# Optimization experiments

Measured on AMD Instinct MI355X. Metric: run time of the kernel, lower is better.

Reference implementation:

```python
import math
import jax
import jax.numpy as jnp
from jax import lax


D_MODEL = 1024
BATCH = 2
SEQ = 16384
DEPTH = 4

GRID_W = 64
CTX_LEN = 256
N_MIXERS = 3
D_FF = 4 * D_MODEL
NORM_EPS = 1e-6

DN_K_HEADS = 8
DN_V_HEADS = 16
DN_HEAD_K = 128
DN_HEAD_V = 128
DN_GROUP = DN_V_HEADS // DN_K_HEADS
DN_K_DIM = DN_K_HEADS * DN_HEAD_K
DN_V_DIM = DN_V_HEADS * DN_HEAD_V
DN_QKV_DIM = 2 * DN_K_DIM + DN_V_DIM
DN_IN_DIM = DN_QKV_DIM + DN_V_DIM + 4 * DN_V_HEADS
SHORT_CONV = 5
DN_CHUNK = 64

GLA_HEADS = 4
GLA_K_DIM = D_MODEL // 2
GLA_V_DIM = D_MODEL
GLA_HEAD_K = GLA_K_DIM // GLA_HEADS
GLA_HEAD_V = GLA_V_DIM // GLA_HEADS
GLA_GATE_RANK = 16
GLA_GATE_NORMALIZER = 16.0
GLA_IN_DIM = 2 * GLA_K_DIM + 2 * GLA_V_DIM + 2 * GLA_GATE_RANK
GLA_CHUNK = 64

ATTN_Q_HEADS = 8
ATTN_KV_HEADS = 2
ATTN_HEAD_DIM = 128
ATTN_GROUP = ATTN_Q_HEADS // ATTN_KV_HEADS
ATTN_Q_DIM = ATTN_Q_HEADS * ATTN_HEAD_DIM
ATTN_KV_DIM = ATTN_KV_HEADS * ATTN_HEAD_DIM
ATTN_IN_DIM = ATTN_Q_DIM + 2 * ATTN_KV_DIM
Q_BLOCK = 128
ROPE_THETA = 10000.0


F32 = jnp.float32


def rms_norm(x, g):
    xf = x.astype(F32)
    y = xf * lax.rsqrt(jnp.mean(xf * xf, axis=-1, keepdims=True) + NORM_EPS)
    return (y * g.astype(F32)).astype(x.dtype)


def l2_normalize(x):
    xf = x.astype(F32)
    return xf * lax.rsqrt(jnp.sum(xf * xf, axis=-1, keepdims=True) + NORM_EPS)


def modulate(h, shift, scale):
    return h * (1.0 + scale) + shift


def squared_relu_ffn(h, w1, w2):
    return jnp.square(jax.nn.relu(h @ w1)) @ w2


def short_conv(u, w):
    n = u.shape[1]
    pad = SHORT_CONV // 2
    up = jnp.pad(u, ((0, 0), (pad, pad), (0, 0)))
    out = up[:, 0:n] * w[:, 0]
    for tap in range(1, SHORT_CONV):
        out = out + up[:, tap:tap + n] * w[:, tap]
    return out


def to_chunks(t, chunk):
    b, h, n = t.shape[:3]
    t = t.reshape((b, h, n // chunk, chunk) + t.shape[3:])
    return jnp.moveaxis(t, 2, 0)


def from_chunks(t):
    t = jnp.moveaxis(t, 0, 2)
    b, h, nc, chunk = t.shape[:4]
    return t.reshape((b, h, nc * chunk) + t.shape[4:])


def time_flip(t):
    return jnp.flip(t, axis=2)


def identity(t):
    return t


def axial_rope_tables(n_rows):
    row = jnp.repeat(jnp.arange(n_rows), GRID_W).astype(F32)
    col = jnp.tile(jnp.arange(GRID_W), n_rows).astype(F32)
    axis_dim = ATTN_HEAD_DIM // 2
    inv_freq = jnp.power(ROPE_THETA, -jnp.arange(0, axis_dim, 2, dtype=F32) / axis_dim)
    ang_row = row[:, None] * inv_freq
    ang_col = col[:, None] * inv_freq
    return jnp.cos(ang_row), jnp.sin(ang_row), jnp.cos(ang_col), jnp.sin(ang_col)


def rotate_pairs(x, cos, sin):
    x1, x2 = jnp.split(x, 2, axis=-1)
    cs, sn = cos[:, None, :], sin[:, None, :]
    return jnp.concatenate([x1 * cs - x2 * sn, x1 * sn + x2 * cs], axis=-1)


def apply_axial_rope(x, tables):
    cos_r, sin_r, cos_c, sin_c = tables
    xf = x.astype(F32)
    half = ATTN_HEAD_DIM // 2
    y = jnp.concatenate([rotate_pairs(xf[..., :half], cos_r, sin_r),
                         rotate_pairs(xf[..., half:], cos_c, sin_c)], axis=-1)
    return y.astype(x.dtype)


def gated_delta_rule(q, k, v, g, beta, state):
    c = DN_CHUNK
    tri = jnp.tril(jnp.ones((c, c), dtype=bool))
    strict = jnp.tril(jnp.ones((c, c), dtype=bool), -1)
    eye = jnp.eye(c, dtype=F32)

    def step(s, xs):
        qc, kc, vc, gc, bc = xs
        qc = jnp.repeat(qc, DN_GROUP, axis=1)
        kc = jnp.repeat(kc, DN_GROUP, axis=1)
        gcum = jnp.cumsum(gc, axis=-1)
        decay = jnp.exp(jnp.where(tri, gcum[..., :, None] - gcum[..., None, :], -jnp.inf))
        kk = jnp.einsum('bhid,bhjd->bhij', kc, kc)
        m = jnp.where(strict, bc[..., :, None] * kk * decay, 0.0)
        rhs = jnp.concatenate([vc * bc[..., None], kc * (bc * jnp.exp(gcum))[..., None]], axis=-1)
        sol = lax.linalg.triangular_solve(eye + m, rhs, left_side=True, lower=True, unit_diagonal=True)
        u, w = sol[..., :DN_HEAD_V], sol[..., DN_HEAD_V:]
        v_new = u - jnp.einsum('bhid,bhdv->bhiv', w, s)
        a_qk = jnp.einsum('bhid,bhjd->bhij', qc, kc) * decay
        o = (jnp.einsum('bhid,bhdv->bhiv', qc * jnp.exp(gcum)[..., None], s)
             + jnp.einsum('bhij,bhjv->bhiv', a_qk, v_new))
        tail = jnp.exp(gcum[..., -1:] - gcum)
        s = (s * jnp.exp(gcum[..., -1])[..., None, None]
             + jnp.einsum('bhjd,bhjv->bhdv', kc * tail[..., None], v_new))
        return s, o

    xs = (to_chunks(q, c), to_chunks(k, c), to_chunks(v, c), to_chunks(g, c), to_chunks(beta, c))
    state, o = lax.scan(step, state, xs)
    return from_chunks(o), state


def gla_rule(q, k, v, gk, state):
    c = GLA_CHUNK
    tri = jnp.tril(jnp.ones((c, c), dtype=bool))[:, :, None]

    def step(s, xs):
        qc, kc, vc, gc = xs
        bcum = jnp.cumsum(gc, axis=-2)
        rel = jnp.exp(jnp.where(tri, bcum[..., :, None, :] - bcum[..., None, :, :], -jnp.inf))
        a_qk = jnp.einsum('bhid,bhjd,bhijd->bhij', qc, kc, rel)
        o = (jnp.einsum('bhij,bhjv->bhiv', a_qk, vc)
             + jnp.einsum('bhid,bhdv->bhiv', qc * jnp.exp(bcum), s))
        last = bcum[..., -1:, :]
        s = (s * jnp.exp(last[..., 0, :])[..., None]
             + jnp.einsum('bhjd,bhjv->bhdv', kc * jnp.exp(last - bcum), vc))
        return s, o

    xs = (to_chunks(q, c), to_chunks(k, c), to_chunks(v, c), to_chunks(gk, c))
    state, o = lax.scan(step, state, xs)
    return from_chunks(o), state


def deltanet_mixer(hx, hc, w_in, conv_w, a_log, dt_bias, norm_g, w_out, with_ctx_out):
    def project(h):
        bsz, n, _ = h.shape
        p = h @ w_in
        qkv = jax.nn.silu(short_conv(p[..., :DN_QKV_DIM], conv_w))
        z = p[..., DN_QKV_DIM:DN_QKV_DIM + DN_V_DIM]
        ab = p[..., DN_QKV_DIM + DN_V_DIM:].astype(F32)
        q = l2_normalize(qkv[..., :DN_K_DIM].reshape(bsz, n, DN_K_HEADS, DN_HEAD_K)) * DN_HEAD_K ** -0.5
        k = l2_normalize(qkv[..., DN_K_DIM:2 * DN_K_DIM].reshape(bsz, n, DN_K_HEADS, DN_HEAD_K))
        v = qkv[..., 2 * DN_K_DIM:].reshape(bsz, n, DN_V_HEADS, DN_HEAD_V).astype(F32)
        a = ab[..., :2 * DN_V_HEADS].reshape(bsz, n, 2, DN_V_HEADS)
        b = ab[..., 2 * DN_V_HEADS:].reshape(bsz, n, 2, DN_V_HEADS)
        g = -jnp.exp(a_log.astype(F32)) * jax.nn.softplus(a + dt_bias.astype(F32))
        beta = jax.nn.sigmoid(b)
        return (jnp.swapaxes(q, 1, 2), jnp.swapaxes(k, 1, 2), jnp.swapaxes(v, 1, 2),
                jnp.moveaxis(g, 1, -1), jnp.moveaxis(beta, 1, -1), z)

    qx, kx, vx, gx, bx, zx = project(hx)
    qc, kc, vc, gc, bc, zc = project(hc)
    bsz = hx.shape[0]
    out_x, out_c = [], []
    for d in range(2):
        flip = time_flip if d == 1 else identity
        state0 = jnp.zeros((bsz, DN_V_HEADS, DN_HEAD_K, DN_HEAD_V), F32)
        oc, state_c = gated_delta_rule(flip(qc), flip(kc), flip(vc), flip(gc[:, d]), flip(bc[:, d]), state0)
        ox, _ = gated_delta_rule(flip(qx), flip(kx), flip(vx), flip(gx[:, d]), flip(bx[:, d]), state_c)
        out_x.append(flip(ox))
        out_c.append(flip(oc))

    def readout(o, z):
        bsz_, n = z.shape[:2]
        o = rms_norm(jnp.swapaxes(o, 1, 2), norm_g)
        o = o * jax.nn.silu(z.reshape(bsz_, n, DN_V_HEADS, DN_HEAD_V).astype(F32))
        return o.reshape(bsz_, n, DN_V_DIM).astype(z.dtype) @ w_out

    yx = readout(out_x[0] + out_x[1], zx)
    yc = readout(out_c[0] + out_c[1], zc) if with_ctx_out else None
    return yx, yc


def gla_mixer(hx, hc, w_in, gate_w2, gate_b2, norm_g, w_out, with_ctx_out):
    def project(h):
        bsz, n, _ = h.shape
        p = h @ w_in
        q = p[..., :GLA_K_DIM].reshape(bsz, n, GLA_HEADS, GLA_HEAD_K).astype(F32) * GLA_HEAD_K ** -0.5
        k = p[..., GLA_K_DIM:2 * GLA_K_DIM].reshape(bsz, n, GLA_HEADS, GLA_HEAD_K).astype(F32)
        v = p[..., 2 * GLA_K_DIM:2 * GLA_K_DIM + GLA_V_DIM].reshape(bsz, n, GLA_HEADS, GLA_HEAD_V).astype(F32)
        gate = p[..., 2 * GLA_K_DIM + GLA_V_DIM:2 * GLA_K_DIM + 2 * GLA_V_DIM]
        low = p[..., 2 * GLA_K_DIM + 2 * GLA_V_DIM:].reshape(bsz, n, 2, GLA_GATE_RANK)
        logits = jnp.einsum('btdr,drk->btdk', low, gate_w2) + gate_b2
        gk = jax.nn.log_sigmoid(logits.astype(F32)) / GLA_GATE_NORMALIZER
        gk = gk.reshape(bsz, n, 2, GLA_HEADS, GLA_HEAD_K).transpose(0, 2, 3, 1, 4)
        return jnp.swapaxes(q, 1, 2), jnp.swapaxes(k, 1, 2), jnp.swapaxes(v, 1, 2), gk, gate

    qx, kx, vx, gx, zx = project(hx)
    qc, kc, vc, gc, zc = project(hc)
    bsz = hx.shape[0]
    out_x, out_c = [], []
    for d in range(2):
        flip = time_flip if d == 1 else identity
        state0 = jnp.zeros((bsz, GLA_HEADS, GLA_HEAD_K, GLA_HEAD_V), F32)
        oc, state_c = gla_rule(flip(qc), flip(kc), flip(vc), flip(gc[:, d]), state0)
        ox, _ = gla_rule(flip(qx), flip(kx), flip(vx), flip(gx[:, d]), state_c)
        out_x.append(flip(ox))
        out_c.append(flip(oc))

    def readout(o, z):
        bsz_, n = z.shape[:2]
        o = rms_norm(jnp.swapaxes(o, 1, 2), norm_g)
        o = o * jax.nn.silu(z.reshape(bsz_, n, GLA_HEADS, GLA_HEAD_V).astype(F32))
        return o.reshape(bsz_, n, GLA_V_DIM).astype(z.dtype) @ w_out

    yx = readout(out_x[0] + out_x[1], zx)
    yc = readout(out_c[0] + out_c[1], zc) if with_ctx_out else None
    return yx, yc


def attention_mixer(hx, hc, w_in, q_norm_g, k_norm_g, w_out, rope, with_ctx_out):
    def project(h):
        bsz, n, _ = h.shape
# ... rest of the reference not shown
```

## Files before the change

### kernel.hip

```cpp
#include <hip/hip_runtime.h>
#include <hip/hip_bf16.h>
#include <hip/hip_cooperative_groups.h>
#include <cstdio>
#include <cstdint>
namespace cg = cooperative_groups;
__device__ __forceinline__ int opaque_tid() { int t = threadIdx.x; asm volatile("" : "+v"(t)); return t; }
namespace pg8 {
#define PG8_LAS __attribute__((address_space(3)))
typedef unsigned short bf16_t;
typedef short bf16x8 __attribute__((ext_vector_type(8)));
typedef float f32x4 __attribute__((ext_vector_type(4)));
typedef unsigned u32x4 __attribute__((ext_vector_type(4)));
constexpr int BM = 256, BK = 64, HALF = 128, HTB = HALF * BK * 2  , STAGE_BYTES = 8 * HTB, NXCD = 8, WGM = 8;

__host__ __device__ __forceinline__ int lds_byte(int r, int c) { const int st = (r >> 4) * 2 + (c >> 5), rr = r & 15, cc = c & 31, ob = rr * 64 + cc * 2; return st * 1024 + (ob ^ (((ob >> 9) & 1) << 5)); }
__host__ __device__ __forceinline__ void stage_rc(int b, int& R, int& C) { const int st = b / 1024, sb = b % 1024, swz = sb ^ (((sb >> 9) & 1) << 5); R = (st >> 1) * 16 + swz / 64; C = (st & 1) * 32 + (swz % 64) / 2; }
__host__ __device__ __forceinline__ int perm32(int rho) { const int n = rho >> 4, i = rho & 15; return 8 * (i >> 2) + 4 * n + (i & 3); }

struct Unit { int pm, pn; };
struct Gemm { const bf16_t* A; const bf16_t* Bt; int M, N, K; };

struct StaticOrder {
    int nM, nN, nwg, G, c;
    __host__ __device__ void init(int M, int N, int G_, int c_) { nM = M / BM; nN = N / BM; nwg = nM * nN; G = G_; c = c_; }
// ... 276 lines not shown
#undef PK
}
__device__ __forceinline__ void pv_d0(f32x16* o, int vb, bf16x8 pa0, bf16x8 pa1, bf16x8 pa2, bf16x8 pa3) {
  pv_one<0>(o[0], vb, pa0, pa1, pa2, pa3); pv_one<1>(o[1], vb, pa0, pa1, pa2, pa3); pv_one<2>(o[2], vb, pa0, pa1, pa2, pa3); pv_one<3>(o[3], vb, pa0, pa1, pa2, pa3);
}

template <typename TQ>
__device__ __forceinline__ void attn_dense_body(const TQ* __restrict__ Qb, const bf16* __restrict__ Kh, const bf16* __restrict__ Vh,
                                                bf16* __restrict__ Ob, int seq, char* lds) {
  using St = Stage<bf16>; using SQ = Stage<TQ>;
  const int tid = opaque_tid(), wid = tid >> 6, lane = tid & 63, r32 = lane & 31, hi = lane >> 5;
  bf16* V_lds = (bf16*)lds; bf16* K_lds = (bf16*)(lds + 2 * SHM_V);
  float* ws = (float*)(lds + 2 * SHM_V + 2 * SHM_K) + wid * 64; float* li_l = ws; float* al_l = ws + 32;
  float m_reg = -1e30f, l_reg = 0; f32x16 o[4] = {}; bf16x8 qr[8];
  const TQ* Qw = Qb + (long)(wid * QBLK + r32) * LDQ + hi * 8;
#pragma unroll
  for (int d0 = 0; d0 < 8; ++d0) qr[d0] = SQ::tobf(SQ::ld8(Qw + d0 * 16));
  const int sr = tid >> 4, sc = (tid & 15) * 8, vst0 = v_st(sr, sc), vst1 = v_st(32 + sr, sc);
  const int vb0 = (int)(uintptr_t)V_lds + v_rd_base(lane);
  struct { typename St::T vs0, vs1, ks0, ks1; } sr_[SDEPTH];
#define SLOAD(i, k0) do { sr_[i].vs0 = St::ld8(&Vh[(long)((k0) + sr) * LDK + sc]); sr_[i].vs1 = St::ld8(&Vh[(long)((k0) + 32 + sr) * LDK + sc]); \
    sr_[i].ks0 = St::ld8(&Kh[(long)((k0) + sr) * LDK + sc]); sr_[i].ks1 = St::ld8(&Kh[(long)((k0) + 32 + sr) * LDK + sc]); } while (0)
#define SWRITE(b, i) do { *(bf16x8*)((char*)V_lds + (b) * SHM_V + vst0) = St::tobf(sr_[i].vs0);          \
    *(bf16x8*)((char*)V_lds + (b) * SHM_V + vst1) = St::tobf(sr_[i].vs1); int kc = sc * 2;               \
    *(bf16x8*)((char*)K_lds + (b) * SHM_K + KSWZ(sr, kc)) = St::tobf(sr_[i].ks0);                       \
    *(bf16x8*)((char*)K_lds + (b) * SHM_K + KSWZ(32 + sr, kc)) = St::tobf(sr_[i].ks1); } while (0)
#define SWAIT() do { if constexpr (SDEPTH == 2) asm volatile("s_waitcnt vmcnt(4)" ::: "memory"); else asm volatile("s_waitcnt vmcnt(0)" ::: "memory"); } while (0)
#define RESC(a) do { if (__any((a) < 1.f)) { if (hi == 0) al_l[r32] = (a); asm volatile("s_waitcnt lgkmcnt(0)" ::: "memory"); \
    for (int d = 0; d < 4; ++d) for (int r = 0; r < 16; ++r) o[d][r] *= al_l[crow(r, hi)]; } } while (0)
  f32x16 pA0, pA1, pB0, pB1; float mnA, mnB, alA, alB; bf16x8 pa0, pa1, pa2, pa3; const int NT = seq / KVBLK;
  constexpr int SE = 0, SO = SDEPTH - 1;
  SLOAD(SE, 0); asm volatile("s_waitcnt vmcnt(0)" ::: "memory"); SWRITE(0, SE); __syncthreads();
  qkt(pA0, pA1, K_lds, qr, r32, hi); partialSM(pA0, pA1, m_reg, mnA, alA);
  SLOAD(SO, KVBLK); if constexpr (SDEPTH == 2) { if (2 < NT) SLOAD(SE, 2 * KVBLK); }
  SWAIT(); SWRITE(1, SO); __syncthreads();
  for (int j = 1; j + 1 < NT; j += 2) {
    SBAR(); qkt(pB0, pB1, (bf16*)((char*)K_lds + SHM_K), qr, r32, hi);
    finishSM(pA0, pA1, alA, l_reg, pa0, pa1, pa2, pa3); SBAR();
    SLOAD(SO, (j + SDEPTH) * KVBLK); SBAR();
    pv_d0(o, vb0, pa0, pa1, pa2, pa3); partialSM(pB0, pB1, m_reg, mnB, alB);
    __syncthreads(); SWAIT(); SWRITE(0, SE);
    RESC(alB); __syncthreads();
    SBAR(); qkt(pA0, pA1, K_lds, qr, r32, hi);
    finishSM(pB0, pB1, alB, l_reg, pa0, pa1, pa2, pa3); SBAR();
    if (SDEPTH == 1 || j + 3 < NT) SLOAD(SE, (j + 1 + SDEPTH) * KVBLK); SBAR();
    pv_d0(o, vb0 + (int)SHM_V, pa0, pa1, pa2, pa3); partialSM(pA0, pA1, m_reg, mnA, alA);
    __syncthreads(); SWAIT(); SWRITE(1, SO);
    RESC(alA); __syncthreads();
  }
  SBAR(); qkt(pB0, pB1, (bf16*)((char*)K_lds + SHM_K), qr, r32, hi);
  finishSM(pA0, pA1, alA, l_reg, pa0, pa1, pa2, pa3); SBAR();
  pv_d0(o, vb0, pa0, pa1, pa2, pa3); partialSM(pB0, pB1, m_reg, mnB, alB);
  __syncthreads(); RESC(alB);
  finishSM(pB0, pB1, alB, l_reg, pa0, pa1, pa2, pa3); SBAR();
  pv_d0(o, vb0 + (int)SHM_V, pa0, pa1, pa2, pa3);
  if (hi == 0) li_l[r32] = l_reg; asm volatile("s_waitcnt lgkmcnt(0)" ::: "memory");
  float rli[16];
#pragma unroll
  for (int r = 0; r < 16; ++r) rli[r] = __builtin_amdgcn_rcpf(li_l[crow(r, hi)]);
  bf16* Ow = Ob + (long)(wid * QBLK) * LDO;
#pragma unroll
  for (int r = 0; r < 16; ++r) { int orow = crow(r, hi);
    for (int d0 = 0; d0 < 4; ++d0) Ow[(long)orow * LDO + d0 * 32 + r32] = __float2bfloat16(o[d0][r] * rli[r]); }
#undef SLOAD
#undef SWRITE
#undef SWAIT
#undef RESC
}

}
#define LAS __attribute__((address_space(3)))
typedef unsigned short bf16_t;
typedef short bf16x8 __attribute__((ext_vector_type(8)));
typedef short s16x4 __attribute__((ext_vector_type(4)));
typedef float f32x4 __attribute__((ext_vector_type(4)));
typedef float f32x16 __attribute__((ext_vector_type(16)));
typedef unsigned u32x4 __attribute__((ext_vector_type(4)));
typedef unsigned u32x2 __attribute__((ext_vector_type(2)));
using pg8::cvtpk_s; using pg8::bf_lo; using pg8::bf_hi; using pg8::silu_f;

constexpr int DM = 1024, SEQ = 16384, CTXL = 256, NLAT = 2 * SEQ, MROWS = NLAT + 2 * CTXL, DFF = 4096;
constexpr float EPS = 1e-6f;
constexpr size_t MiB = 1u << 20;
constexpr size_t WS_MOD = 0, WS_CTX = 1 * MiB, WS_WT = 4 * MiB, WS_H = 41 * MiB, WS_AB = 106 * MiB, WS_RSTD = 115 * MiB, WS_P = 118 * MiB, WS_O = 378 * MiB, WS_END = 508 * MiB;
constexpr size_t WT_A = WS_WT, WT_Z = WS_WT + 9 * MiB, WT_O = WS_WT + 13 * MiB, WT_1 = WS_WT + 17 * MiB, WT_2 = WS_WT + 25 * MiB;
constexpr size_t WS_QM = 313 * MiB, WS_KM = 378 * MiB, WS_OGLA = 443 * MiB, WS_AQ = 41 * MiB, WS_EL = 74 * MiB;
constexpr size_t WS_TP = 4 * MiB, WS_HALO = 378 * MiB;
constexpr size_t WS_QR = 216 * MiB, WS_KR = 281 * MiB, WS_VR = 298 * MiB;
constexpr int SKV = SEQ + CTXL;
constexpr int LDS_BYTES = 155648;
enum { OP_MOD, OP_PREP, OP_GEMM_IN, OP_DNSCAN, OP_DNREDO, OP_GEMM_Z, OP_GEMM_OUT, OP_NORM2, OP_FFN1, OP_FFN2, OP_GLAPREP, OP_GLASCAN, OP_GLAGATE, OP_QKROPE, OP_ATTN, OP_DNHALO, OP_DNCONV, OP_DNT };

struct Args { const float* in[25]; float* out; unsigned char* ws; int ph_lo, ph_hi; };

__device__ __forceinline__ float wave_sum(float v) {
#pragma unroll
    for (int o = 1; o < 64; o <<= 1) v += __shfl_xor(v, o);
    return v;
}
__device__ __forceinline__ float softplus_f(float x) { return x > 20.f ? x : log1pf(__expf(x)); }
__device__ __forceinline__ float logsigmoid_f(float x) { return fminf(x, 0.f) - log1pf(__expf(-fabsf(x))); }
__device__ __forceinline__ bf16_t f2bf(float f) { return (bf16_t)(cvtpk_s(f, 0.f) & 0xffffu); }
__device__ __forceinline__ float bf2f(bf16_t v) { return __builtin_bit_cast(float, (unsigned)v << 16); }

__device__ __forceinline__ void transpose_item(const float* W, int ldw, int c0, int ncols, int K, bf16_t* WT, int row_off, LAS float* scr, int item, int lane) {
    const int nblk = ncols / 32, kb = item / nblk, nb = item % nblk, k0 = 64 * kb, n0 = 32 * nb;
#pragma unroll 8
    for (int i = 0; i < 32; ++i) { const int kk = 2 * i + (lane >> 5); scr[kk * 33 + (lane & 31)] = W[(size_t)(k0 + kk) * ldw + c0 + n0 + (lane & 31)]; }
    asm volatile("s_waitcnt lgkmcnt(0)" ::: "memory");
    const int c = lane & 7;
#pragma unroll
    for (int j = 0; j < 4; ++j) { const int n = (lane >> 3) + 8 * j; const LAS float* s = scr + (8 * c) * 33 + n;
        u32x4 o; o.x = cvtpk_s(s[0 * 33], s[1 * 33]); o.y = cvtpk_s(s[2 * 33], s[3 * 33]); o.z = cvtpk_s(s[4 * 33], s[5 * 33]); o.w = cvtpk_s(s[6 * 33], s[7 * 33]);
        *(u32x4*)(WT + (size_t)(row_off + n0 + n) * K + k0 + 8 * c) = o; }
    asm volatile("s_waitcnt lgkmcnt(0)" ::: "memory");
}
__device__ __forceinline__ void transpose_mat(const float* W, int ldw, int c0, int ncols, int K, bf16_t* WT, int row_off, LAS float* scr, int gw, int NGW, int lane) {
    const int nitems = (K / 64) * (ncols / 32);
    for (int it = gw; it < nitems; it += NGW) transpose_item(W, ldw, c0, ncols, K, WT, row_off, scr, it, lane);
}
__device__ __forceinline__ void normmod_rows(const float* xl, const float* xc, const float* g, const float* modl, int sidx, bf16_t* H, int gw, int NGW, int lane) {
    for (int row = gw; row < MROWS; row += NGW) {
        const float* xr = row < NLAT ? xl + (size_t)row * DM : xc + (size_t)(row - NLAT) * DM;
        const int mi = row < SEQ ? 0 : (row < NLAT ? 1 : 2);
        const float* sh = modl + (size_t)mi * 6144 + (size_t)sidx * 1024; const float* sc = sh + 1024;
        f32x4 v[4]; float ss = 0.f;
#pragma unroll
        for (int j = 0; j < 4; ++j) { v[j] = *(const f32x4*)(xr + 4 * lane + 256 * j); ss += (v[j][0] * v[j][0] + v[j][1] * v[j][1]) + (v[j][2] * v[j][2] + v[j][3] * v[j][3]); }
        const float rinv = rsqrtf(wave_sum(ss) * (1.f / DM) + EPS);
#pragma unroll
        for (int j = 0; j < 4; ++j) { const int c = 4 * lane + 256 * j; const f32x4 gg = *(const f32x4*)(g + c), s1 = *(const f32x4*)(sc + c), s0 = *(const f32x4*)(sh + c);
            f32x4 y;
#pragma unroll
            for (int e = 0; e < 4; ++e) y[e] = v[j][e] * rinv * gg[e] * (1.f + s1[e]) + s0[e];
            u32x2 w; w.x = cvtpk_s(y[0], y[1]); w.y = cvtpk_s(y[2], y[3]); *(u32x2*)(H + (size_t)row * DM + c) = w; }
    }
}
#define BAR_LDS() do { asm volatile("s_waitcnt lgkmcnt(0)" ::: "memory"); __builtin_amdgcn_s_barrier(); asm volatile("" ::: "memory"); } while (0)
__device__ __forceinline__ int crow(int x, int h) { return (x & 3) + 8 * (x >> 2) + 4 * h; }
#define MFMA32(a, b, c) __builtin_amdgcn_mfma_f32_32x32x16_bf16((a), (b), (c), 0, 0, 0)
__device__ __forceinline__ bf16x8 frag_nat(const LAS bf16_t* img, int LD, int row, int ks, int h) { return *(const LAS bf16x8*)(img + row * LD + 16 * ks + 8 * h); }
__device__ __forceinline__ bf16x8 frag_perm(const LAS bf16_t* img, int LD, int row, int ks, int h) {
    const s16x4 lo = *(const LAS s16x4*)(img + row * LD + 16 * ks + 4 * h), hi = *(const LAS s16x4*)(img + row * LD + 16 * ks + 8 + 4 * h);
    return __builtin_shufflevector(lo, hi, 0, 1, 2, 3, 4, 5, 6, 7);
}
__device__ __forceinline__ s16x4 tr4(const LAS bf16_t* p) { return __builtin_bit_cast(s16x4, __builtin_amdgcn_ds_read_tr16_b64_v4i16((LAS s16x4*)p)); }
__device__ __forceinline__ bf16x8 frag_tr(const LAS bf16_t* img, int LD, int m0, int ks, int lane) {
    const int i16 = lane & 15, q = i16 >> 2, p = i16 & 3, blk = (lane >> 4) & 1, h = lane >> 5;
    const LAS bf16_t* a = img + (16 * ks + 4 * h + q) * LD + m0 + 16 * blk + 4 * p;
    const s16x4 lo = tr4(a), hi = tr4(a + 8 * LD);
    return __builtin_shufflevector(lo, hi, 0, 1, 2, 3, 4, 5, 6, 7);
}
__device__ __forceinline__ bf16x8 pack_step(const f32x16& x, int s) {
    u32x4 p; p.x = cvtpk_s(x[8 * s + 0], x[8 * s + 1]); p.y = cvtpk_s(x[8 * s + 2], x[8 * s + 3]); p.z = cvtpk_s(x[8 * s + 4], x[8 * s + 5]); p.w = cvtpk_s(x[8 * s + 6], x[8 * s + 7]);
    return __builtin_bit_cast(bf16x8, p);
}
__device__ __forceinline__ void dn_halo_phase(const bf16_t* P, bf16_t* HALO, int G) {
    const int tid = opaque_tid();
    for (size_t e = (size_t)blockIdx.x * 512 + tid; e < (size_t)520 * 4 * 512; e += (size_t)G * 512) {
        const int c = (int)(e & 511), j = (int)((e >> 9) & 3), rb = (int)(e >> 11);
        const int row = rb * 64 + (j < 2 ? j : 60 + j);
        ((u32x4*)(HALO + ((size_t)rb * 4 + j) * 4096))[c] = ((const u32x4*)(P + (size_t)row * 4096))[c];
    }
}
__device__ __forceinline__ void unpack8(const u32x4 v, float (&f)[8]) { f[0] = bf_lo(v.x); f[1] = bf_hi(v.x); f[2] = bf_lo(v.y); f[3] = bf_hi(v.y); f[4] = bf_lo(v.z); f[5] = bf_hi(v.z); f[6] = bf_lo(v.w); f[7] = bf_hi(v.w); }
__device__ __forceinline__ void dn_conv_phase(bf16_t* P, const bf16_t* HALO, const float* conv_w, int G) {
// ... 617 lines not shown
    const int tid0 = opaque_tid(), wv = __builtin_amdgcn_readfirstlane(tid0 >> 6), role = wv >> 2, w = wv & 3;
    for (int unit = blockIdx.x; unit < 32; unit += gridDim.x) {
        const int b = unit >> 4, head = (unit >> 2) & 3, hf = (unit >> 1) & 1, dir = unit & 1;
        __syncthreads();
        if (role == 1) {
            GlPre pre;
            { int rb0; bool f0; dn_step_rb(0, dir, b, rb0, f0); gl_prefetch(pre, P, QM, KM, AQ, EL, rb0, dir, head, hf, opaque_tid() & 255); }
            for (int j = 0; j < 260; ++j) {
                const int t = opaque_tid() & 255;
                LAS unsigned char* base = lds + (j & 1) * GL_DIR;
                LAS bf16_t* Qm = (LAS bf16_t*)(base + GL_QM); LAS bf16_t* Km = (LAS bf16_t*)(base + GL_KM); LAS bf16_t* Vb = (LAS bf16_t*)(base + GL_VB); LAS bf16_t* Ab = (LAS bf16_t*)(base + GL_AB);
                LAS float* el = (LAS float*)(base + GL_EL);
                const int r0 = t >> 4, c8 = 8 * (t & 15);
#pragma unroll
                for (int v = 0; v < 4; ++v) { const int i = r0 + 16 * v, ip = dir ? 63 - i : i;
                    *(LAS u32x4*)(Qm + i * 136 + c8) = pre.q4[v]; *(LAS u32x4*)(Km + i * 136 + c8) = pre.k4[v]; *(LAS u32x4*)(Vb + ip * 136 + c8) = pre.v4[v]; }
                { const int c = t, row = c >> 3, cc = c & 7; *(LAS u32x4*)(Ab + row * 72 + 8 * cc) = pre.a0; }
                { const int c = 256 + t, row = c >> 3, cc = c & 7; *(LAS u32x4*)(Ab + row * 72 + 8 * cc) = pre.a1; }
                if (t < 128) el[t] = __expf(pre.elv);
                if (j + 1 < 260) { int rbn; bool fn; dn_step_rb(j + 1, dir, b, rbn, fn); gl_prefetch(pre, P, QM, KM, AQ, EL, rbn, dir, head, hf, t); }
                BAR_LDS();
            }
            BAR_LDS();
        } else {
            f32x16 S[4];
#pragma unroll
            for (int kt = 0; kt < 4; ++kt)
#pragma unroll
                for (int x = 0; x < 16; ++x) S[kt][x] = 0.f;
            BAR_LDS();
            for (int step = 0; step < 260; ++step) {
                const int lane = opaque_tid() & 63, r = lane & 31, h = lane >> 5;
                LAS unsigned char* base = lds + (step & 1) * GL_DIR;
                LAS bf16_t* Qm = (LAS bf16_t*)(base + GL_QM); LAS bf16_t* Km = (LAS bf16_t*)(base + GL_KM); LAS bf16_t* Vb = (LAS bf16_t*)(base + GL_VB); LAS bf16_t* Ab = (LAS bf16_t*)(base + GL_AB);
                LAS float* el = (LAS float*)(base + GL_EL);
                int rb; bool f_; dn_step_rb(step, dir, b, rb, f_);
#pragma unroll
                for (int kt = 0; kt < 4; ++kt)
#pragma unroll
                    for (int x = 0; x < 16; ++x) S[kt][x] *= el[32 * kt + crow(x, h)];
                bf16x8 Vf[4];
#pragma unroll
                for (int ks = 0; ks < 4; ++ks) Vf[ks] = frag_tr(Vb, 136, 32 * w, ks, lane);
                f32x16 O[2];
#pragma unroll
                for (int mt = 0; mt < 2; ++mt) {
#pragma unroll
                    for (int x = 0; x < 16; ++x) O[mt][x] = 0.f;
#pragma unroll
                    for (int ks = 0; ks < 4; ++ks) if (ks < 2 * mt + 2) O[mt] = MFMA32(frag_perm(Ab, 72, 32 * mt + r, ks, h), Vf[ks], O[mt]);
                }
                __builtin_amdgcn_sched_barrier(0);
#pragma unroll
                for (int ks = 0; ks < 8; ++ks) {
                    const bf16x8 sp = pack_step(S[ks >> 1], ks & 1);
#pragma unroll
                    for (int mt = 0; mt < 2; ++mt) O[mt] = MFMA32(frag_perm(Qm, 136, 32 * mt + r, ks, h), sp, O[mt]);
                    if (ks & 1) __builtin_amdgcn_sched_barrier(0);
                }
#pragma unroll
                for (int mt = 0; mt < 2; ++mt)
#pragma unroll
                    for (int x = 0; x < 16; ++x) Vb[(32 * mt + crow(x, h)) * 136 + 32 * w + r] = f2bf(O[mt][x]);
                __builtin_amdgcn_sched_barrier(0);
#pragma unroll
                for (int ks = 0; ks < 4; ++ks) {
#pragma unroll
                    for (int kt = 0; kt < 4; ++kt) S[kt] = MFMA32(frag_tr(Km, 136, 32 * kt, ks, lane), Vf[ks], S[kt]);
                    __builtin_amdgcn_sched_barrier(0);
                }
                asm volatile("s_waitcnt lgkmcnt(0)" ::: "memory");
                {
                    const int rr_ = lane >> 2, c8_ = 8 * (lane & 3);
#pragma unroll
                    for (int v = 0; v < 4; ++v) { const int ip_ = rr_ + 16 * v, i_ = dir ? 63 - ip_ : ip_; const int oc_ = head * 256 + hf * 128 + 32 * w + c8_;
                        bf16_t* dst_ = dir ? P + (size_t)(rb * 64 + i_) * 3072 + oc_ : OB + (size_t)(rb * 64 + i_) * 1024 + oc_;
                        *(u32x4*)dst_ = *(const LAS u32x4*)(Vb + ip_ * 136 + 32 * w + c8_); }
                }
                BAR_LDS();
            }
        }
    }
}
#define DUP_DN 0
#define DN_VARIANT 0
#define DN_VAR_PARITY0 0
#define DUP_GLA 0
#define DUP_ATT 0
#define DUP_GIN 0
#define DUP_FFN1 0
constexpr unsigned long long pack_ops(const int* ops, int n) { unsigned long long v = 0; for (int i = 0; i < n; ++i) v |= (unsigned long long)ops[i] << (5 * i); return v; }
struct OpList { unsigned long long code; int n; };
constexpr OpList make_list(int mix) {
    int ops[16] = {}; int n = 0;
    ops[n++] = OP_PREP; ops[n++] = OP_GEMM_IN; if (DUP_GIN && mix != 0) ops[n++] = OP_GEMM_IN;
    if (mix == 0) { ops[n++] = OP_DNHALO; ops[n++] = OP_DNCONV; ops[n++] = OP_DNT; ops[n++] = OP_DNSCAN; if (DUP_DN) ops[n++] = OP_DNSCAN; ops[n++] = OP_DNREDO; ops[n++] = OP_GEMM_Z; }
    else if (mix == 1) { ops[n++] = OP_GLAPREP; ops[n++] = OP_GLASCAN; ops[n++] = OP_GLAGATE; }
    else { ops[n++] = OP_QKROPE; ops[n++] = OP_ATTN; if (DUP_ATT) ops[n++] = OP_ATTN; }
    ops[n++] = OP_GEMM_OUT; ops[n++] = OP_NORM2; ops[n++] = OP_FFN1; if (DUP_FFN1 && mix != 0) ops[n++] = OP_FFN1; ops[n++] = OP_FFN2;
    return OpList{pack_ops(ops, n), n};
}
constexpr OpList L_DN = make_list(0), L_GL = make_list(1), L_AT = make_list(2);
constexpr int NPHASE = 1 + 2 * L_DN.n + L_GL.n + L_AT.n;
__device__ __forceinline__ void decode_phase(int ph, int& layer, int& op) {
    if (ph == 0) { layer = 0; op = OP_MOD; return; }
    int p = ph - 1;
    if (p < L_DN.n) { layer = 0; op = (int)((L_DN.code >> (5 * p)) & 31ull); return; } p -= L_DN.n;
    if (p < L_GL.n) { layer = 1; op = (int)((L_GL.code >> (5 * p)) & 31ull); return; } p -= L_GL.n;
    if (p < L_AT.n) { layer = 2; op = (int)((L_AT.code >> (5 * p)) & 31ull); return; } p -= L_AT.n;
    layer = 3; op = (int)((L_DN.code >> (5 * p)) & 31ull);
}

__global__ void __launch_bounds__(512, 2) mega(Args args) {
    extern __shared__ __attribute__((aligned(16))) unsigned char lds_raw[];
    LAS unsigned char* lds = (LAS unsigned char*)lds_raw;
    cg::grid_group grid = cg::this_grid();
    const int G = gridDim.x, NGW = G * 8;
    unsigned char* ws = args.ws;
    const float* x_in = args.in[0]; const float* c_in = args.in[1]; const float* ctx_in = args.in[2]; const float* cctx_in = args.in[3];
    const float* ada_w = args.in[4]; const float* ada_b = args.in[5]; const float* norm_mix_g = args.in[6]; const float* norm_ffn_g = args.in[7];
    const float* ffn_w1 = args.in[8]; const float* ffn_w2 = args.in[9];
    float* MOD = (float*)(ws + WS_MOD); float* CTXC = (float*)(ws + WS_CTX); bf16_t* H = (bf16_t*)(ws + WS_H); float* ABF = (float*)(ws + WS_AB); float* RSTD = (float*)(ws + WS_RSTD);
    bf16_t* PB = (bf16_t*)(ws + WS_P); float* out = args.out;

    for (int ph = args.ph_lo; ph < args.ph_hi; ++ph) {
        int layer, op; decode_phase(ph, layer, op);
        const int mix = layer % 3, slot = layer / 3;
        const float* modl = MOD + (size_t)layer * 3 * 6144;
        const float* xl = layer == 0 ? x_in : out; const float* xc = layer == 0 ? ctx_in : CTXC;
        if (op == OP_MOD) {
            const int tid = opaque_tid(), lane = tid & 63, wave = __builtin_amdgcn_readfirstlane(tid >> 6); const int gw = blockIdx.x * 8 + wave; (void)lane; (void)gw; (void)tid;
            LAS float* sl = (LAS float*)lds; LAS float* red = sl + 3 * 1024;
            for (int e = tid; e < 3 * 1024; e += 512) { const float v = e < 2048 ? c_in[e] : cctx_in[e - 2048]; sl[e] = silu_f(v); }
            __syncthreads();
            for (int item = blockIdx.x; item < 4 * 96; item += G) {
                const int ly = item / 96, col = (item % 96) * 64 + lane;
                const float* wp = ada_w + ((size_t)ly * 1024 + 128 * wave) * 6144 + col;
                float a0 = 0.f, a1 = 0.f, a2 = 0.f;
#pragma unroll 8
                for (int k = 0; k < 128; ++k) { const float wv = wp[(size_t)k * 6144]; const int kk = 128 * wave + k; a0 += sl[kk] * wv; a1 += sl[1024 + kk] * wv; a2 += sl[2048 + kk] * wv; }
                red[(wave * 3 + 0) * 64 + lane] = a0; red[(wave * 3 + 1) * 64 + lane] = a1; red[(wave * 3 + 2) * 64 + lane] = a2;
                __syncthreads();
                if (tid < 192) { const int m = tid >> 6; float s = ada_b[(size_t)ly * 6144 + col];
#pragma unroll
                    for (int w2 = 0; w2 < 8; ++w2) s += red[(w2 * 3 + m) * 64 + lane];
                    MOD[((size_t)ly * 3 + m) * 6144 + col] = s; }
                __syncthreads();
            }
        } else if (op == OP_PREP) {
            const int tid = opaque_tid(), lane = tid & 63, wave = __builtin_amdgcn_readfirstlane(tid >> 6); const int gw = blockIdx.x * 8 + wave; (void)lane; (void)gw; (void)tid;
            LAS float* scr = (LAS float*)(lds + wave * 16384);
            unsigned z0 = 0u; asm volatile("" : "+v"(z0)); const u32x4 zv = (u32x4){z0, z0, z0, z0};
            bf16_t* wtA = (bf16_t*)(ws + WT_A); bf16_t* wtZ = (bf16_t*)(ws + WT_Z); bf16_t* wtO = (bf16_t*)(ws + WT_O); bf16_t* wt1 = (bf16_t*)(ws + WT_1); bf16_t* wt2 = (bf16_t*)(ws + WT_2);
            if (mix == 0) {
                const float* w_in = args.in[10] + (size_t)slot * 1024 * 6208; const float* w_out = args.in[15] + (size_t)slot * 2048 * 1024;
                transpose_mat(w_in, 6208, 0, 4096, 1024, wtA, 0, scr, gw, NGW, lane);
                transpose_mat(w_in, 6208, 6144, 64, 1024, wtA, 4096, scr, gw, NGW, lane);
                for (size_t e = (size_t)blockIdx.x * 512 + tid; e < (size_t)192 * 1024 * 2 / 16; e += (size_t)G * 512) ((u32x4*)(wtA + (size_t)4160 * 1024))[e] = zv;
            } else if (mix == 1) {
                const float* w_in = args.in[16]; const float* w_out = args.in[20];
                transpose_mat(w_in, 3104, 0, 3104, 1024, wtA, 0, scr, gw, NGW, lane);
                for (size_t e = (size_t)blockIdx.x * 512 + tid; e < (size_t)224 * 1024 * 2 / 16; e += (size_t)G * 512) ((u32x4*)(wtA + (size_t)3104 * 1024))[e] = zv;
                transpose_mat(w_out, 1024, 0, 1024, 1024, wtO, 0, scr, gw, NGW, lane);
            } else {
                const float* w_in = args.in[21]; const float* w_out = args.in[24];
                transpose_mat(w_in, 1536, 0, 1536, 1024, wtA, 0, scr, gw, NGW, lane);
                transpose_mat(w_out, 1024, 0, 1024, 1024, wtO, 0, scr, gw, NGW, lane);
            }
            if (mix != 0) {
                transpose_mat(ffn_w1 + (size_t)layer * 1024 * 4096, 4096, 0, 4096, 1024, wt1, 0, scr, gw, NGW, lane);
                transpose_mat(ffn_w2 + (size_t)layer * 4096 * 1024, 1024, 0, 1024, 4096, wt2, 0, scr, gw, NGW, lane);
            }
            normmod_rows(xl, xc, norm_mix_g + (size_t)layer * 1024, modl, 0, H, gw, NGW, lane);
        } else if (op == OP_DNREDO) {
            const int tid = opaque_tid(), lane = tid & 63, wave = __builtin_amdgcn_readfirstlane(tid >> 6); const int gw = blockIdx.x * 8 + wave; (void)lane; (void)gw; (void)tid;
            LAS float* scr = (LAS float*)(lds + wave * 16384);
            const float* w_in = args.in[10] + (size_t)slot * 1024 * 6208; const float* w_out = args.in[15] + (size_t)slot * 2048 * 1024;
            transpose_mat(w_in, 6208, 4096, 2048, 1024, (bf16_t*)(ws + WT_Z), 0, scr, gw, NGW, lane);
            transpose_mat(w_out, 1024, 0, 1024, 2048, (bf16_t*)(ws + WT_O), 0, scr, gw, NGW, lane);
            transpose_mat(ffn_w1 + (size_t)layer * 1024 * 4096, 4096, 0, 4096, 1024, (bf16_t*)(ws + WT_1), 0, scr, gw, NGW, lane);
            transpose_mat(ffn_w2 + (size_t)layer * 4096 * 1024, 1024, 0, 1024, 4096, (bf16_t*)(ws + WT_2), 0, scr, gw, NGW, lane);
            normmod_rows(xl, xc, norm_mix_g + (size_t)layer * 1024, modl, 0, H, gw, NGW, lane);
            const bf16_t* OB = (const bf16_t*)(ws + WS_O);
            for (int row = gw; row < MROWS; row += NGW) {
                const u32x4* p = (const u32x4*)(OB + (size_t)row * 2048 + 32 * lane); float ss = 0.f;
#pragma unroll
                for (int v = 0; v < 4; ++v) { const u32x4 q = p[v]; const float a0 = bf_lo(q.x), a1 = bf_hi(q.x), a2 = bf_lo(q.y), a3 = bf_hi(q.y), a4 = bf_lo(q.z), a5 = bf_hi(q.z), a6 = bf_lo(q.w), a7 = bf_hi(q.w);
                    ss += (a0 * a0 + a1 * a1) + (a2 * a2 + a3 * a3) + (a4 * a4 + a5 * a5) + (a6 * a6 + a7 * a7); }
                ss += __shfl_xor(ss, 1); ss += __shfl_xor(ss, 2);
                if ((lane & 3) == 0) RSTD[(size_t)row * 16 + (lane >> 2)] = rsqrtf(ss * (1.f / 128.f) + EPS);
            }
        } else if (op == OP_DNHALO) {
            dn_halo_phase(PB, (bf16_t*)(ws + WS_HALO), G);
        } else if (op == OP_DNCONV) {
            dn_conv_phase(PB, (const bf16_t*)(ws + WS_HALO), args.in[11] + (size_t)slot * 4096 * 5, G);
        } else if (op == OP_DNT) {
            dn_t_phase(lds, PB, ABF, (bf16_t*)(ws + WS_TP), args.in[12] + (size_t)slot * 32, args.in[13] + (size_t)slot * 32, G);
            {
                unsigned z0 = 0u; asm volatile("" : "+v"(z0)); const u32x4 zv = (u32x4){z0, z0, z0, z0}; u32x4* zp = (u32x4*)(ws + WS_O);
// ... 15 lines not shown
                else { g.N = 1536; E.ldc = 1536; }
            } else if (op == OP_GEMM_Z) {
                g.Bt = (const bf16_t*)(ws + WT_Z); g.N = 2048; E.mode = 2; E.O = OBUF; E.ldc = 2048;
            } else if (op == OP_GEMM_OUT) {
                g.A = OBUF; g.K = mix == 0 ? 2048 : 1024; g.Bt = (const bf16_t*)(ws + WT_O); g.N = 1024; E.mode = 3; E.gidx = 2;
            } else if (op == OP_FFN1) {
                g.Bt = (const bf16_t*)(ws + WT_1); g.N = 4096; E.mode = 1; E.ldc = 4096;
            } else {
                g.A = PB; g.K = 4096; g.Bt = (const bf16_t*)(ws + WT_2); g.N = 1024; E.mode = 3; E.gidx = 5; E.src_lat = out; E.src_ctx = CTXC;
            }
            pg8::StaticOrder S; S.init(g.M, g.N, G, (int)blockIdx.x);
#ifndef NO_GEMM
            pg8::gemm_phase<pg8::Epi, pg8::StaticOrder, true, true>(lds, g, S, E);
#endif
        } else if (op == OP_DNSCAN) {
#ifndef NO_DN
            if (DN_VARIANT && (ph & 1) == 0) dn_scan3<DN_VARIANT>(lds, PB, ABF, (const bf16_t*)(ws + WS_TP), (bf16_t*)(ws + WS_O)); else dn_scan3<0>(lds, PB, ABF, (const bf16_t*)(ws + WS_TP), (bf16_t*)(ws + WS_O));
#endif
        } else if (op == OP_GLAPREP) {
            gla_prep_phase(lds, PB, ABF, args.in[17], args.in[18], (bf16_t*)(ws + WS_QM), (bf16_t*)(ws + WS_KM), (bf16_t*)(ws + WS_AQ), (float*)(ws + WS_EL), G);
        } else if (op == OP_GLASCAN) {
#ifndef NO_GLA
            gla_scan3(lds, PB, (const bf16_t*)(ws + WS_QM), (const bf16_t*)(ws + WS_KM), (const bf16_t*)(ws + WS_AQ), (const float*)(ws + WS_EL), (bf16_t*)(ws + WS_OGLA));
#endif
        } else if (op == OP_GLAGATE) {
            const int tid = opaque_tid(), lane = tid & 63, wave = __builtin_amdgcn_readfirstlane(tid >> 6); const int gw = blockIdx.x * 8 + wave; (void)lane; (void)gw; (void)tid;
            bf16_t* OB = (bf16_t*)(ws + WS_OGLA); const float* ng = args.in[19];
            for (int row = gw; row < MROWS; row += NGW) {
                u32x4* p = (u32x4*)(OB + (size_t)row * 1024 + 16 * lane); const u32x4* gp = (const u32x4*)(PB + (size_t)row * 3072 + 2048 + 16 * lane); const u32x4* pb2 = (const u32x4*)(PB + (size_t)row * 3072 + 16 * lane);
                float o[16], z[16]; float ss = 0.f;
#pragma unroll
                for (int v = 0; v < 2; ++v) { const u32x4 q = p[v], gq = gp[v], q2 = pb2[v];
                    o[8 * v + 0] = bf_lo(q.x) + bf_lo(q2.x); o[8 * v + 1] = bf_hi(q.x) + bf_hi(q2.x); o[8 * v + 2] = bf_lo(q.y) + bf_lo(q2.y); o[8 * v + 3] = bf_hi(q.y) + bf_hi(q2.y); o[8 * v + 4] = bf_lo(q.z) + bf_lo(q2.z); o[8 * v + 5] = bf_hi(q.z) + bf_hi(q2.z); o[8 * v + 6] = bf_lo(q.w) + bf_lo(q2.w); o[8 * v + 7] = bf_hi(q.w) + bf_hi(q2.w);
                    z[8 * v + 0] = bf_lo(gq.x); z[8 * v + 1] = bf_hi(gq.x); z[8 * v + 2] = bf_lo(gq.y); z[8 * v + 3] = bf_hi(gq.y); z[8 * v + 4] = bf_lo(gq.z); z[8 * v + 5] = bf_hi(gq.z); z[8 * v + 6] = bf_lo(gq.w); z[8 * v + 7] = bf_hi(gq.w); }
#pragma unroll
                for (int e = 0; e < 16; ++e) ss += o[e] * o[e];
                ss += __shfl_xor(ss, 1); ss += __shfl_xor(ss, 2); ss += __shfl_xor(ss, 4); ss += __shfl_xor(ss, 8);
                const float rs = rsqrtf(ss * (1.f / 256.f) + EPS); const int cb = (16 * lane) & 255;
#pragma unroll
                for (int v = 0; v < 2; ++v) { float rr[8];
#pragma unroll
                    for (int e = 0; e < 8; ++e) rr[e] = o[8 * v + e] * rs * ng[cb + 8 * v + e] * silu_f(z[8 * v + e]);
                    u32x4 wv; wv.x = cvtpk_s(rr[0], rr[1]); wv.y = cvtpk_s(rr[2], rr[3]); wv.z = cvtpk_s(rr[4], rr[5]); wv.w = cvtpk_s(rr[6], rr[7]); p[v] = wv; }
            }
        } else if (op == OP_QKROPE) {
            const int tid = opaque_tid(), lane = tid & 63, wave = __builtin_amdgcn_readfirstlane(tid >> 6); const int gw = blockIdx.x * 8 + wave; (void)lane; (void)gw; (void)tid;
            bf16_t* QR = (bf16_t*)(ws + WS_QR); bf16_t* KR = (bf16_t*)(ws + WS_KR); bf16_t* VR = (bf16_t*)(ws + WS_VR);
            const float* qg = args.in[22]; const float* kg = args.in[23];
            const int hf = lane >> 5, j = lane & 31, e1 = 64 * hf + j, e2 = e1 + 32;
            const float inv_freq = exp2f(-(float)(2 * j) * (1.f / 64.f) * 13.287712379549449f);
            const float gq1 = qg[e1], gq2 = qg[e2], gk1 = kg[e1], gk2 = kg[e2];
            for (int row = gw; row < MROWS; row += NGW) {
                const bool lat = row < NLAT; const int b = lat ? row / SEQ : (row - NLAT) / CTXL; const int tpos = lat ? row % SEQ : (row - NLAT) % CTXL;
                float cs = 1.f, sn = 0.f;
                if (lat) { const float pos = (float)(hf == 0 ? tpos / 64 : tpos % 64); const float ang = pos * inv_freq; sn = sinf(ang); cs = cosf(ang); }
                const bf16_t* pr = PB + (size_t)row * 1536; const int kpos = lat ? tpos : SEQ + tpos;
#pragma unroll
                for (int hd = 0; hd < 10; ++hd) {
                    const float x1 = bf2f(pr[hd * 128 + e1]), x2 = bf2f(pr[hd * 128 + e2]);
                    const float rinv = rsqrtf(wave_sum(x1 * x1 + x2 * x2) * (1.f / 128.f) + EPS);
                    const float y1 = x1 * rinv * (hd < 8 ? gq1 : gk1), y2 = x2 * rinv * (hd < 8 ? gq2 : gk2);
                    const float o1 = y1 * cs - y2 * sn, o2 = y1 * sn + y2 * cs;
                    bf16_t* dst = hd < 8 ? QR + (size_t)row * 1024 + hd * 128 : KR + ((size_t)(b * 2 + (hd - 8)) * SKV + kpos) * 128;
                    dst[e1] = f2bf(o1); dst[e2] = f2bf(o2);
                }
#pragma unroll
                for (int kv = 0; kv < 2; ++kv) { bf16_t* dst = VR + ((size_t)(b * 2 + kv) * SKV + kpos) * 128; dst[e1] = pr[1280 + kv * 128 + e1]; dst[e2] = pr[1280 + kv * 128 + e2]; }
            }
        } else if (op == OP_ATTN) {
            const attn::bf16* QR = (const attn::bf16*)(ws + WS_QR); const attn::bf16* KR = (const attn::bf16*)(ws + WS_KR); const attn::bf16* VR = (const attn::bf16*)(ws + WS_VR);
            attn::bf16* OB = (attn::bf16*)(ws + WS_O);
            for (int u = blockIdx.x; u < 1024 + 16; u += G) {
                size_t qoff, koff; int seq;
                if (u < 1024) { const int pair = u >> 8, b = pair >> 1, kvh = pair & 1, hh = (u >> 6) & 3, qb = u & 63, head = kvh * 4 + hh;
                    qoff = ((size_t)b * SEQ + (size_t)qb * 256) * 1024 + head * 128; koff = (size_t)(b * 2 + kvh) * SKV * 128; seq = SKV; }
                else { const int jx = u - 1024, b = jx >> 3, head = jx & 7, kvh = head >> 2;
                    qoff = ((size_t)NLAT + (size_t)b * CTXL) * 1024 + head * 128; koff = ((size_t)(b * 2 + kvh) * SKV + SEQ) * 128; seq = CTXL; }
                __syncthreads();
#ifndef NO_ATT
                attn::attn_dense_body<attn::bf16>(QR + qoff, KR + koff, VR + koff, OB + qoff, seq, (char*)lds_raw);
#endif
            }
        }
        if (ph + 1 < args.ph_hi) grid.sync();
    }
}

#ifndef MK_MULTI
#define MK_MULTI 0
#endif
extern "C" void kernel_launch(void* const* d_in, const int* in_sizes, int n_in, void* d_out, int out_size, void* d_ws, size_t ws_size, hipStream_t stream) {
    static int grid = 0;
    if (grid == 0) {
        if (n_in != 25 || ws_size < WS_END) { fprintf(stderr, "kernel_launch: unexpected n_in %d / ws_size %zu (need %zu)\n", n_in, ws_size, (size_t)WS_END); grid = -1; return; }
        int dev = 0, cus = 0, per_cu = 0;
        hipGetDevice(&dev); hipDeviceGetAttribute(&cus, hipDeviceAttributeMultiprocessorCount, dev);
        if (hipFuncSetAttribute((const void*)mega, hipFuncAttributeMaxDynamicSharedMemorySize, LDS_BYTES) != hipSuccess) { fprintf(stderr, "kernel_launch: hipFuncSetAttribute failed\n"); grid = -1; return; }
        if (hipOccupancyMaxActiveBlocksPerMultiprocessor(&per_cu, (const void*)mega, 512, LDS_BYTES) != hipSuccess || per_cu < 1) { fprintf(stderr, "kernel_launch: occupancy query says %d\n", per_cu); per_cu = 1; }
        (void)hipGetLastError();
        grid = cus * 1;
    }
    if (grid < 0) return;
    Args a{};
    for (int i = 0; i < 25; ++i) a.in[i] = (const float*)d_in[i];
    a.out = (float*)d_out; a.ws = (unsigned char*)d_ws;
#if MK_MULTI
    for (int ph = 0; ph < NPHASE; ++ph) { a.ph_lo = ph; a.ph_hi = ph + 1; hipLaunchKernelGGL(mega, dim3(grid), dim3(512), LDS_BYTES, stream, a); }
#else
    a.ph_lo = 0; a.ph_hi = NPHASE;
    void* kargs[] = {&a};
    hipError_t e = hipLaunchCooperativeKernel((const void*)mega, dim3(grid), dim3(512), kargs, LDS_BYTES, stream);
    if (e != hipSuccess) fprintf(stderr, "cooperative launch failed: %s (grid %d)\n", hipGetErrorString(e), grid);
#endif
}
```

Baseline: 13.62 ms.

## Replace cooperative grid.sync with hierarchical per-XCD atomic barrier

Adds a two-level barrier in workspace memory. Blocks first count arrivals within their XCD, then one leader per XCD increments a top-level counter and waits on a generation word, and the other blocks spin on their XCD's generation word. All phase barriers after the first use this instead of cg grid.sync. The aim is to cut cross-die atomic contention and barrier latency across the many phases. In exchange it needs a memset of the barrier words before each launch and relies on timeout and spin-cap escapes, which could break correctness if they ever trigger.

```diff
diff --git a/kernel.hip b/kernel.hip
--- a/kernel.hip
+++ b/kernel.hip
@@ -382,6 +382,7 @@
 constexpr int DM = 1024, SEQ = 16384, CTXL = 256, NLAT = 2 * SEQ, MROWS = NLAT + 2 * CTXL, DFF = 4096;
 constexpr float EPS = 1e-6f;
 constexpr size_t MiB = 1u << 20;
+constexpr size_t WS_BAR = 512 * 1024, WS_BAR_BYTES = 16384;
 constexpr size_t WS_MOD = 0, WS_CTX = 1 * MiB, WS_WT = 4 * MiB, WS_H = 41 * MiB, WS_AB = 106 * MiB, WS_RSTD = 115 * MiB, WS_P = 118 * MiB, WS_O = 378 * MiB, WS_END = 508 * MiB;
 constexpr size_t WT_A = WS_WT, WT_Z = WS_WT + 9 * MiB, WT_O = WS_WT + 13 * MiB, WT_1 = WS_WT + 17 * MiB, WT_2 = WS_WT + 25 * MiB;
 constexpr size_t WS_QM = 313 * MiB, WS_KM = 378 * MiB, WS_OGLA = 443 * MiB, WS_AQ = 41 * MiB, WS_EL = 74 * MiB;
@@ -1165,6 +1166,74 @@
         }
     }
 }
+#define XB_TMO      128
+#define XB_XCNT(j)  (256  + 64 * (j))
+#define XB_XSUB(j)  (1280 + 64 * (j))
+#define XB_XGEN(j)  (2304 + 64 * (j))
+#define XB_TOP      3328
+#define XB_TOPGEN   3392
+#define XCD_BAR_WORDS 3456
+#define XB_SPIN_CAP (1u << 18)
+
+__device__ __forceinline__ unsigned xb_ld(unsigned* p)              { return __hip_atomic_load(p, __ATOMIC_RELAXED, __HIP_MEMORY_SCOPE_AGENT); }
+__device__ __forceinline__ unsigned xb_add(unsigned* p, unsigned v) { return __hip_atomic_fetch_add(p, v, __ATOMIC_RELAXED, __HIP_MEMORY_SCOPE_AGENT); }
+__device__ __forceinline__ unsigned xb_xcc_id() { return (unsigned)__builtin_amdgcn_s_getreg((3 << 11) | 20) & 0xFu; }
+#define XB_SPIN(cond, bar) do { unsigned _sp = 0; while (cond) { __builtin_amdgcn_s_sleep(1); \
+    if ((++_sp & 255u) == 0u) { if (xb_ld(&(bar)[XB_TMO])) break; if (_sp > XB_SPIN_CAP) { atomicAdd(&(bar)[XB_TMO], 1u); break; } } } } while (0)
+
+struct XcdBarrier {
+    unsigned* bar; unsigned x;
+    volatile LAS unsigned* st;
+};
+
+__device__ __forceinline__ XcdBarrier xcd_barrier_post(unsigned* bar, volatile LAS unsigned* st) {
+    XcdBarrier b; b.bar = bar; b.x = xb_xcc_id(); b.st = st;
+    if (threadIdx.x == 0) (void)xb_add(&bar[XB_XCNT(b.x)], 1u);
+    return b;
+}
+__device__ __forceinline__ void xcd_barrier_complete(unsigned* bar, unsigned x, unsigned& nloc, unsigned& nx) {
+    const unsigned G = gridDim.x * gridDim.y * gridDim.z;
+    unsigned sum, cnt, mine, sp = 0u;
+    for (;;) {
+        sum = 0u; cnt = 0u; mine = 0u;
+#pragma unroll
+        for (unsigned j = 0; j < 16; ++j) { const unsigned c = xb_ld(&bar[XB_XCNT(j)]); sum += c; cnt += (c > 0u) ? 1u : 0u; mine = (j == x) ? c : mine; }
+        if (sum == G) break;
+        __builtin_amdgcn_s_sleep(1);
+        if ((++sp & 255u) == 0u) { if (xb_ld(&bar[XB_TMO])) break; if (sp > XB_SPIN_CAP) { atomicAdd(&bar[XB_TMO], 1u); break; } }
+    }
+    nloc = mine > 0u ? mine : 1u; nx = cnt > 0u ? cnt : 1u;
+}
+
+__device__ __forceinline__ void xcd_barrier(const XcdBarrier& b) {
+    asm volatile("s_waitcnt vmcnt(0)" ::: "memory");
+    __syncthreads();
+    if (threadIdx.x == 0) {
+        unsigned* bar = b.bar;
+        __builtin_amdgcn_s_waitcnt(0);
+        unsigned nloc = b.st[0], nx = b.st[1];
+        if (nloc == 0u) { xcd_barrier_complete(bar, b.x, nloc, nx); b.st[0] = nloc; b.st[1] = nx; }
+        const unsigned old = xb_add(&bar[XB_XSUB(b.x)], 1u);
+        const unsigned gen = old / nloc;
+        if (old + 1u == (gen + 1u) * nloc) {
+            __builtin_amdgcn_fence(__ATOMIC_RELEASE, "agent");
+            asm volatile("s_waitcnt vmcnt(0)" ::: "memory");
+            const unsigned og = xb_add(&bar[XB_TOP], 1u);
+            const unsigned tg = og / nx;
+            if (og + 1u == (tg + 1u) * nx) xb_add(&bar[XB_TOPGEN], 1u);
+            else XB_SPIN(xb_ld(&bar[XB_TOPGEN]) == tg, bar);
+            __builtin_amdgcn_fence(__ATOMIC_ACQUIRE, "agent");
+            xb_add(&bar[XB_XGEN(b.x)], 1u);
+            asm volatile("s_waitcnt vmcnt(0)" ::: "memory");
+        } else {
+            XB_SPIN(xb_ld(&bar[XB_XGEN(b.x)]) == gen, bar);
+            __builtin_amdgcn_fence(__ATOMIC_ACQUIRE, "agent");
+            asm volatile("s_waitcnt vmcnt(0)" ::: "memory");
+        }
+    }
+    __syncthreads();
+}
+
 #define DUP_DN 0
 #define DN_VARIANT 0
 #define DN_VAR_PARITY0 0
@@ -1198,6 +1267,10 @@
     extern __shared__ __attribute__((aligned(16))) unsigned char lds_raw[];
     LAS unsigned char* lds = (LAS unsigned char*)lds_raw;
     cg::grid_group grid = cg::this_grid();
+    volatile LAS unsigned* xb_st = (volatile LAS unsigned*)(lds + LDS_BYTES - 64);
+    if (threadIdx.x < 2) xb_st[threadIdx.x] = 0u;
+    __syncthreads();
+    const XcdBarrier xbar = xcd_barrier_post((unsigned*)(args.ws + WS_BAR), xb_st);
     const int G = gridDim.x, NGW = G * 8;
     unsigned char* ws = args.ws;
     const float* x_in = args.in[0]; const float* c_in = args.in[1]; const float* ctx_in = args.in[2]; const float* cctx_in = args.in[3];
@@ -1379,7 +1452,7 @@
 #endif
             }
         }
-        if (ph + 1 < args.ph_hi) grid.sync();
+        if (ph + 1 < args.ph_hi) { if (ph == 0) grid.sync(); else xcd_barrier(xbar); }
     }
 }
 
@@ -1398,6 +1471,7 @@
         grid = cus * 1;
     }
     if (grid < 0) return;
+    if (hipMemsetAsync((char*)d_ws + WS_BAR, 0, WS_BAR_BYTES, stream) != hipSuccess) { fprintf(stderr, "kernel_launch: memset of barrier words failed\n"); return; }
     Args a{};
     for (int i = 0; i < 25; ++i) a.in[i] = (const float*)d_in[i];
     a.out = (float*)d_out; a.ws = (unsigned char*)d_ws;
```

Measured after the change: 12.77 ms. -6.3%, faster.
